# Optimization experiments

Measured on AMD Instinct MI355X. Metric: run time of the kernel, lower is better.

Reference implementation:

```python
"""Hybrid autoregressive decoder trunk, DEPTH layers.

Each layer has two sandwich-normalised sub-layers.
(1) Parallel-branch token mixing. h = RMSNorm(x) goes through ONE combined input projection whose columns are split among:
  A) HGRN2 gated linear recurrence (8 heads, key/state expansion 128, value 128), chunkwise form, with a per-layer lower-bounded forget gate and an output gate;
  B) multi-scale causal pooling (4 channel groups, trailing mean windows 2/4/8/16 minus the token), followed by a per-group linear map and a per-channel scale;
  C) differential attention (8 heads, two softmax maps per head with ALiBi and a learned lambda, sub-layer RMSNorm);
  plus three D_MODEL-wide sigmoid gate vectors.
  Each branch is projected to D_MODEL, the branches are merged as sum_k sigmoid(gate_k) * branch_k, and then one output projection is applied.
(2) SwiGLU FFN.
Each sub-layer is x <- x + RMSNorm_post(sublayer(RMSNorm_pre(x))).
Input x: (BATCH, SEQ, D_MODEL) float32. Output: (BATCH, SEQ, D_MODEL).
"""
import math
import jax
import jax.numpy as jnp
from jax import lax

D_MODEL = 4096
BATCH = 4
SEQ = 2048
DEPTH = 2

HG_HEADS = 8
HG_DK = 128
HG_DV = 128
HG_WIDTH = HG_HEADS * HG_DV
HG_CHUNK = 64
POOL_WINDOWS = (2, 4, 8, 16)
POOL_GROUPS = 4
POOL_GROUP_DIM = 256
POOL_WIDTH = POOL_GROUPS * POOL_GROUP_DIM
DA_HEADS = 8
DA_HEAD_DIM = 64
DA_VDIM = 2 * DA_HEAD_DIM
DA_WIDTH = DA_HEADS * DA_VDIM
Q_BLOCK = 128
N_BRANCH = 3
FFN_HIDDEN = -(-8 * D_MODEL // (3 * 256)) * 256
NORM_EPS = 1e-6

IN_SPLITS = (
    HG_HEADS * HG_DK,
    HG_HEADS * HG_DK,
    HG_WIDTH,
    HG_WIDTH,
    POOL_WIDTH,
    DA_HEADS * 2 * DA_HEAD_DIM,
    DA_HEADS * 2 * DA_HEAD_DIM,
    DA_WIDTH,
    N_BRANCH * D_MODEL,
)
IN_COLS = sum(IN_SPLITS)


def rms_norm(x, gain):
    xf = x.astype(jnp.float32)
    y = xf * lax.rsqrt(jnp.mean(xf * xf, axis=-1, keepdims=True) + NORM_EPS)
    return (y * gain.astype(jnp.float32)).astype(x.dtype)


def split_columns(proj):
    pieces, start = [], 0
    for size in IN_SPLITS:
        pieces.append(proj[..., start:start + size])
        start += size
    return pieces


def alibi_slopes(n_heads):
    return 2.0 ** (-8.0 * jnp.arange(1, n_heads + 1, dtype=jnp.float32) / n_heads)


def hgrn2_mixer(q, f_raw, v, g, lb, out_gain):
    """q, f_raw: (B,S,HG_HEADS*HG_DK); v, g: (B,S,HG_WIDTH); lb: (HG_HEADS*HG_DK,).
    S_t = diag(f_t) S_{t-1} + (1 - f_t) outer v_t ; o_t = S_t^T q_t, chunkwise."""
    B, S, _ = q.shape
    nc = S // HG_CHUNK
    f = lb.astype(jnp.float32) + (1.0 - lb.astype(jnp.float32)) * jax.nn.sigmoid(f_raw.astype(jnp.float32))
    log_f = jnp.log(f)
    k = 1.0 - f

    def to_chunks(t, d):
        return t.astype(jnp.float32).reshape(B, nc, HG_CHUNK, HG_HEADS, d).transpose(1, 0, 3, 2, 4)

    qc = to_chunks(q, HG_DK) * (HG_DK ** -0.5)
    kc = to_chunks(k, HG_DK)
    gc = to_chunks(log_f, HG_DK)
    vc = to_chunks(v, HG_DV)
    causal = jnp.tril(jnp.ones((HG_CHUNK, HG_CHUNK), dtype=bool))

    def chunk_step(state, inp):
        qb, kb, vb, gb = inp
        b = jnp.cumsum(gb, axis=2)
        o_inter = jnp.einsum('bhtk,bhkv->bhtv', qb * jnp.exp(b), state)
        diff = b[:, :, :, None, :] - b[:, :, None, :, :]
        decay = jnp.exp(jnp.where(causal[:, :, None], diff, -jnp.inf))
        scores = jnp.sum(qb[:, :, :, None, :] * kb[:, :, None, :, :] * decay, axis=-1)
        o_intra = jnp.einsum('bhts,bhsv->bhtv', scores, vb)
        b_last = b[:, :, -1:, :]
        new_state = jnp.exp(b_last[:, :, 0, :])[..., None] * state + jnp.einsum(
            'bhsk,bhsv->bhkv', kb * jnp.exp(b_last - b), vb)
        return new_state, o_inter + o_intra

    state0 = jnp.zeros((B, HG_HEADS, HG_DK, HG_DV), jnp.float32)
    _, o = lax.scan(chunk_step, state0, (qc, kc, vc, gc))
    o = o.transpose(1, 0, 3, 2, 4).reshape(B, S, HG_HEADS, HG_DV)
    o = o * lax.rsqrt(jnp.mean(o * o, axis=-1, keepdims=True) + NORM_EPS)
    o = o.reshape(B, S, HG_WIDTH) * out_gain.astype(jnp.float32)
    return (o * jax.nn.silu(g.astype(jnp.float32))).astype(q.dtype)


def pool_mixer(u, w_groups, scale):
    """u: (B,S,POOL_WIDTH). Per group: causal trailing mean over window w minus token."""
    B, S, _ = u.shape
    uf = u.astype(jnp.float32).reshape(B, S, POOL_GROUPS, POOL_GROUP_DIM)
    cs = jnp.concatenate([jnp.zeros((B, 1, POOL_GROUPS, POOL_GROUP_DIM), jnp.float32),
                          jnp.cumsum(uf, axis=1)], axis=1)
    t = jnp.arange(S)
    outs = []
    for j, w in enumerate(POOL_WINDOWS):
        start = jnp.maximum(t + 1 - w, 0)
        win_sum = cs[:, t + 1, j] - cs[:, start, j]
        count = (t + 1 - start).astype(jnp.float32)[None, :, None]
        outs.append(win_sum / count - uf[:, :, j])
    pooled = jnp.stack(outs, axis=2)
    mixed = jnp.einsum('bsgc,gcd->bsgd', pooled, w_groups.astype(jnp.float32))
    return (mixed.reshape(B, S, POOL_WIDTH) * scale.astype(jnp.float32)).astype(u.dtype)


def diff_attention(q, k, v, lam_params, subln_gain, lambda_init):
    """q, k: (B,S,DA_HEADS*2*DA_HEAD_DIM); v: (B,S,DA_WIDTH). Causal differential
    attention with ALiBi on both maps, swept over 128-query blocks."""
    B, S, _ = q.shape
    nb = S // Q_BLOCK
    qf = q.astype(jnp.float32).reshape(B, S, DA_HEADS, 2, DA_HEAD_DIM) * (DA_HEAD_DIM ** -0.5)
    kf = k.astype(jnp.float32).reshape(B, S, DA_HEADS, 2, DA_HEAD_DIM)
    vf = v.astype(jnp.float32).reshape(B, S, DA_HEADS, DA_VDIM)
    lp = lam_params.astype(jnp.float32)
    lam = jnp.exp(jnp.sum(lp[0] * lp[1])) - jnp.exp(jnp.sum(lp[2] * lp[3])) + lambda_init
    slopes = alibi_slopes(DA_HEADS)
    key_pos = jnp.arange(S)
    q_blocks = qf.reshape(B, nb, Q_BLOCK, DA_HEADS, 2, DA_HEAD_DIM).transpose(1, 0, 2, 3, 4, 5)

    def one_block(args):
        q_blk, blk = args
        q_pos = blk * Q_BLOCK + jnp.arange(Q_BLOCK)
        dist = (q_pos[:, None] - key_pos[None, :]).astype(jnp.float32)
        bias = -slopes[:, None, None] * dist
        s = jnp.einsum('bqhmd,bkhmd->bhmqk', q_blk, kf) + bias[None, :, None]
        s = jnp.where(dist >= 0, s, -jnp.inf)
        p = jax.nn.softmax(s, axis=-1)
        a = p[:, :, 0] - lam * p[:, :, 1]
        return jnp.einsum('bhqk,bkhv->bqhv', a, vf)

    o = lax.map(one_block, (q_blocks, jnp.arange(nb)))
    o = o.transpose(1, 0, 2, 3, 4).reshape(B, S, DA_HEADS, DA_VDIM)
    o = o * lax.rsqrt(jnp.mean(o * o, axis=-1, keepdims=True) + NORM_EPS) * subln_gain.astype(jnp.float32)
    o = o * (1.0 - lambda_init)
    return o.reshape(B, S, DA_WIDTH).astype(q.dtype)


def setup_inputs(seed: int = 0) -> dict:
    key = jax.random.key(seed)
    ks = jax.random.split(key, 20)
    L, D, F = DEPTH, D_MODEL, FFN_HIDDEN

    def nrm(k, shape, scale):
        return jax.random.normal(k, shape, jnp.float32) * scale

    def gain(k, shape):
        return 1.0 + 0.02 * jax.random.normal(k, shape, jnp.float32)

    return {
        "x": nrm(ks[0], (BATCH, SEQ, D), 1.0),
        "norm_mix_pre": gain(ks[1], (L, D)),
        "norm_mix_post": gain(ks[2], (L, D)),
        "norm_ffn_pre": gain(ks[3], (L, D)),
        "norm_ffn_post": gain(ks[4], (L, D)),
        "w_in": nrm(ks[5], (L, D, IN_COLS), D ** -0.5),
        "hgrn_lb_logits": nrm(ks[6], (L, HG_HEADS * HG_DK), 0.5),
        "hgrn_out_norm": gain(ks[7], (L, HG_WIDTH)),
        "pool_w": nrm(ks[8], (L, POOL_GROUPS, POOL_GROUP_DIM, POOL_GROUP_DIM), POOL_GROUP_DIM ** -0.5),
        "pool_scale": gain(ks[9], (L, POOL_WIDTH)),
        "diff_lambda": nrm(ks[10], (L, 4, DA_HEAD_DIM), 0.1),
        "diff_subln": gain(ks[11], (L, DA_VDIM)),
        "w_up_a": nrm(ks[12], (L, HG_WIDTH, D), HG_WIDTH ** -0.5),
        "w_up_b": nrm(ks[13], (L, POOL_WIDTH, D), POOL_WIDTH ** -0.5),
        "w_up_c": nrm(ks[14], (L, DA_WIDTH, D), DA_WIDTH ** -0.5),
        "w_out": nrm(ks[15], (L, D, D), D ** -0.5),
        "w_ffn_gate": nrm(ks[16], (L, D, F), D ** -0.5),
        "w_ffn_up": nrm(ks[17], (L, D, F), D ** -0.5),
        "w_ffn_down": nrm(ks[18], (L, F, D), F ** -0.5),
    }


def reference(x, norm_mix_pre, norm_mix_post, norm_ffn_pre, norm_ffn_post, w_in,
              hgrn_lb_logits, hgrn_out_norm, pool_w, pool_scale, diff_lambda, diff_subln,
              w_up_a, w_up_b, w_up_c, w_out, w_ffn_gate, w_ffn_up, w_ffn_down):
    B, S, D = x.shape
    lb_all = jnp.cumsum(jax.nn.softmax(hgrn_lb_logits.astype(jnp.float32), axis=0), axis=0)
    lb_all = lb_all - lb_all[0:1]
    for l in range(DEPTH):
        lambda_init = 0.8 - 0.6 * math.exp(-0.3 * l)
        h = rms_norm(x, norm_mix_pre[l])
        proj = h @ w_in[l]
        hq, hf, hv, hg, pu, dq, dk, dv, gate_logits = split_columns(proj)
        y_a = hgrn2_mixer(hq, hf, hv, hg, lb_all[l], hgrn_out_norm[l])
        y_b = pool_mixer(pu, pool_w[l], pool_scale[l])
        y_c = diff_attention(dq, dk, dv, diff_lambda[l], diff_subln[l], lambda_init)
        gates = jax.nn.sigmoid(gate_logits.astype(jnp.float32)).reshape(B, S, N_BRANCH, D)
        merged = (gates[:, :, 0] * (y_a @ w_up_a[l])
                  + gates[:, :, 1] * (y_b @ w_up_b[l])
                  + gates[:, :, 2] * (y_c @ w_up_c[l])).astype(x.dtype)
        x = x + rms_norm(merged @ w_out[l], norm_mix_post[l])
        h = rms_norm(x, norm_ffn_pre[l])
        ff = (jax.nn.silu(h @ w_ffn_gate[l]) * (h @ w_ffn_up[l])) @ w_ffn_down[l]
        x = x + rms_norm(ff, norm_ffn_post[l])
    return x
```

## Files before the change

kernel.hip:

```cpp
#include <hip/hip_runtime.h>
#include <hip/hip_bf16.h>
#include <cstdio>
#include <cstdint>
#include <cmath>

namespace pg8 {
#define PG8_LAS __attribute__((address_space(3)))
typedef unsigned short bf16_t;
typedef short bf16x8 __attribute__((ext_vector_type(8)));
typedef float f32x4 __attribute__((ext_vector_type(4)));
typedef float f32x2 __attribute__((ext_vector_type(2)));
typedef unsigned u32x4 __attribute__((ext_vector_type(4)));
typedef unsigned u32x2 __attribute__((ext_vector_type(2)));
constexpr int BM = 256, BK = 64, HALF = 128, HTB = HALF * BK * 2  , STAGE_BYTES = 8 * HTB, NXCD = 8, WGM = 8;

__host__ __device__ __forceinline__ int lds_byte(int r, int c) { const int st = (r >> 4) * 2 + (c >> 5), rr = r & 15, cc = c & 31, ob = rr * 64 + cc * 2; return st * 1024 + (ob ^ (((ob >> 9) & 1) << 5)); }
__host__ __device__ __forceinline__ void stage_rc(int b, int& R, int& C) { const int st = b / 1024, sb = b % 1024, swz = sb ^ (((sb >> 9) & 1) << 5); R = (st >> 1) * 16 + swz / 64; C = (st & 1) * 32 + (swz % 64) / 2; }
__host__ __device__ __forceinline__ int perm32(int rho) { const int n = rho >> 4, i = rho & 15; return 8 * (i >> 2) + 4 * n + (i & 3); }

struct Unit { int pm, pn, kind; const char* a; const char* b; };

struct TileOrder {
    int nM, nN, nwg, G, c;
    __device__ __forceinline__ void init(int nM_, int nN_, int G_, int c_) { nM = nM_; nN = nN_; nwg = nM * nN; G = G_; c = c_; }
// ... 376 lines not shown
constexpr int NWAVES = 8, NTHR = NWAVES * 64;
#ifndef MK_N_LAUNCHES
#define MK_N_LAUNCHES 1
#endif
constexpr int N_LAUNCHES = MK_N_LAUNCHES;

constexpr int BATCH = 4, SEQ = 2048, DM = 4096, DEPTH = 2, M = BATCH * SEQ;
constexpr int NCOL = 20480, FFN = 11008, NGU = 2 * FFN;
constexpr int C_HQ = 0, C_HF = 1024, C_HV = 2048, C_HG = 3072, C_PU = 4096, C_DQ = 5120, C_DK = 6144, C_DV = 7168, C_GATE = 8192;
constexpr float EPS = 1e-6f;
constexpr float QSCALE_HG = 0.08838834764831845f;
constexpr int PH_PER_LAYER = 10, NPHASES = 1 + PH_PER_LAYER * DEPTH;
static_assert(N_LAUNCHES == 1 || N_LAUNCHES == NPHASES, "MK_N_LAUNCHES must be 1 or 21");

constexpr size_t MiB = 1u << 20;
constexpr size_t WS_CTL = 0, CTL_ZERO_BYTES = 1 * MiB;
constexpr size_t WS_LB = 1 * MiB;
constexpr size_t WS_POOLW = 2 * MiB;
constexpr size_t WS_WUP = 4 * MiB;
constexpr size_t WS_WOUT = 52 * MiB;
constexpr size_t WS_WDN = 116 * MiB;
constexpr size_t WS_WIN = 288 * MiB;
constexpr size_t WS_WGU = 608 * MiB;
constexpr size_t WS_H = 952 * MiB;
constexpr size_t WS_PROJ = 1016 * MiB;
constexpr size_t WS_ATTO = 1336 * MiB;
constexpr size_t WS_Y = 1368 * MiB;
constexpr size_t WS_POOLED = 1416 * MiB;
constexpr size_t WS_MERGED = 1432 * MiB;
constexpr size_t WS_Z = 1496 * MiB;
constexpr size_t WS_HGL = 1624 * MiB;
constexpr size_t WS_HGS = 1688 * MiB;
constexpr size_t WS_HGD = 1752 * MiB;
constexpr size_t WS_END = 1753 * MiB;
static_assert(WS_WUP + (size_t)DEPTH * 3 * 4096 * 1024 * 2 <= WS_WOUT && WS_WOUT + (size_t)DEPTH * 4096 * 4096 * 2 <= WS_WDN && WS_WDN + (size_t)DEPTH * 4096 * FFN * 2 <= WS_WIN, "ws map 1");
static_assert(WS_WIN + (size_t)DEPTH * NCOL * 4096 * 2 <= WS_WGU && WS_WGU + (size_t)DEPTH * NGU * 4096 * 2 <= WS_H && WS_H + (size_t)M * DM * 2 <= WS_PROJ && WS_PROJ + (size_t)M * NCOL * 2 <= WS_ATTO, "ws map 2");
static_assert(WS_ATTO + (size_t)M * 2048 * 2 <= WS_Y && WS_Y + (size_t)3 * M * 1024 * 2 <= WS_POOLED && WS_POOLED + (size_t)M * 1024 * 2 <= WS_MERGED && WS_MERGED + (size_t)M * DM * 2 <= WS_Z && WS_Z + (size_t)M * DM * 4 <= WS_HGL, "ws map 3");
static_assert(WS_HGL + (size_t)1024 * 16384 * 4 <= WS_HGS && WS_HGS + (size_t)1024 * 16384 * 4 <= WS_HGD && WS_HGD + (size_t)1024 * 128 * 4 <= WS_END && (size_t)M * FFN * 2 <= (size_t)M * NCOL * 2, "ws map 4");
constexpr int CW_BAR = 4096;

constexpr int RING_OFF = 0, RING_BYTES = 131072;
constexpr int LDSCTL_OFF = RING_BYTES, MISC_OFF = LDSCTL_OFF + 320;
constexpr int LDS_BYTES = 147456;
static_assert(MISC_OFF + 128 <= LDS_BYTES, "LDS map");

#define GAS __attribute__((address_space(1)))
#define LAS __attribute__((address_space(3)))
typedef unsigned short bf16;
typedef unsigned v4u __attribute__((ext_vector_type(4)));
typedef unsigned v2u __attribute__((ext_vector_type(2)));
typedef float f32x4 __attribute__((ext_vector_type(4)));
typedef GAS unsigned gu32;
#define RLX_AGENT __ATOMIC_RELAXED, __HIP_MEMORY_SCOPE_AGENT
#define LDS_WAIT() asm volatile("s_waitcnt lgkmcnt(0)" ::: "memory")
#define VM_WAIT() asm volatile("s_waitcnt vmcnt(0)" ::: "memory")
__device__ __forceinline__ unsigned f2bf(float f) { unsigned u = __builtin_bit_cast(unsigned, f); return (u + 0x7fffu + ((u >> 16) & 1u)) >> 16; }
__device__ __forceinline__ unsigned pk2(float lo, float hi) { return f2bf(lo) | (f2bf(hi) << 16); }
__device__ __forceinline__ float bflo(unsigned w) { return __uint_as_float(w << 16); }
__device__ __forceinline__ float bfhi(unsigned w) { return __uint_as_float(w & 0xffff0000u); }
__device__ __forceinline__ void unpack8(const v4u w, float (&f)[8]) { f[0] = bflo(w.x); f[1] = bfhi(w.x); f[2] = bflo(w.y); f[3] = bfhi(w.y); f[4] = bflo(w.z); f[5] = bfhi(w.z); f[6] = bflo(w.w); f[7] = bfhi(w.w); }
__device__ __forceinline__ v4u pack8(const float (&f)[8]) { v4u w; w.x = pk2(f[0], f[1]); w.y = pk2(f[2], f[3]); w.z = pk2(f[4], f[5]); w.w = pk2(f[6], f[7]); return w; }
__device__ __forceinline__ float sigmoidf_(float z) { return 1.0f / (1.0f + __expf(-z)); }

#define XB_TMO      128
#define XB_XCNT(j)  (256  + 64 * (j))
#define XB_XSUB(j)  (1280 + 64 * (j))
#define XB_XGEN(j)  (2304 + 64 * (j))
#define XB_TOP      3328
#define XB_TOPGEN   3392
#define XCD_BAR_WORDS 3456
#define XB_SPIN_CAP (1u << 18)
// ... 77 lines not shown
__device__ __forceinline__ float wave_sum(float v) {
    v += xor_lane<1>(v); v += xor_lane<2>(v); v += xor_lane<4>(v); v += xor_lane<8>(v); v += xor_lane<16>(v); v += xor_lane<32>(v);
    return v;
}

__device__ __forceinline__ void p0_transpose_item(const float* W, int K, int N, bf16* WT, int drow0, LAS float* scr, int k0, int n0, int lane) {
#pragma unroll 8
    for (int i = 0; i < 32; ++i) { const int kk = 2 * i + (lane >> 5); scr[kk * 33 + (lane & 31)] = W[(size_t)(k0 + kk) * N + n0 + (lane & 31)]; }
    LDS_WAIT(); asm volatile("" ::: "memory");
    const int c = lane & 7;
#pragma unroll
    for (int j = 0; j < 4; ++j) { const int n = (lane >> 3) + 8 * j; const LAS float* s = scr + (8 * c) * 33 + n;
        v4u o; o.x = pk2(s[0 * 33], s[1 * 33]); o.y = pk2(s[2 * 33], s[3 * 33]); o.z = pk2(s[4 * 33], s[5 * 33]); o.w = pk2(s[6 * 33], s[7 * 33]);
        *(GAS v4u*)(WT + (size_t)(drow0 + n) * K + k0 + 8 * c) = o; }
    LDS_WAIT(); asm volatile("" ::: "memory");
}
__device__ __forceinline__ void rms_row_to_bf16(int lane, const float* xrow, const float* gain, bf16* orow) {
    const GAS f32x4* xr = (const GAS f32x4*)xrow + lane; const GAS f32x4* gr = (const GAS f32x4*)gain + lane;
    f32x4 v[16]; float s = 0.f;
#pragma unroll
    for (int j = 0; j < 16; ++j) { v[j] = xr[64 * j]; s += (v[j].x * v[j].x + v[j].y * v[j].y) + (v[j].z * v[j].z + v[j].w * v[j].w); }
    const float rstd = 1.0f / sqrtf(wave_sum(s) * (1.f / DM) + EPS);
    GAS v2u* o8 = (GAS v2u*)orow + lane;
#pragma unroll
    for (int j = 0; j < 16; ++j) { const f32x4 g = gr[64 * j]; v2u w; w.x = pk2(v[j].x * rstd * g.x, v[j].y * rstd * g.y); w.y = pk2(v[j].z * rstd * g.z, v[j].w * rstd * g.w); o8[64 * j] = w; }
}
#define AIN(A, i) ({ int i_ = (i); asm volatile("" : "+s"(i_)); (A).in[i_]; })
__device__ __forceinline__ void p0_prologue(Frame& F, const Args& A) {
    LAS float* scr = (LAS float*)(F.lds + RING_OFF + F.wave * 16384);
    const int gw = F.vcu * NWAVES + F.wave, NGW = F.G * NWAVES;
    constexpr int I_IN = (DM / 64) * (NCOL / 32), I_UP = (1024 / 64) * (DM / 32), I_OUT = (DM / 64) * (DM / 32), I_G = (DM / 64) * (FFN / 32), I_DN = (FFN / 64) * (DM / 32), I_PL = (256 / 64) * (256 / 32);
    constexpr int I_LAYER = I_IN + 3 * I_UP + I_OUT + 2 * I_G + I_DN + 4 * I_PL;
    for (int it = gw; it < DEPTH * I_LAYER; it += NGW) {
        const int l = it / I_LAYER; int r = it - l * I_LAYER;
        const float* W; bf16* WT; int K, N, mode = 0;
        if (r < I_IN) { W = AIN(A, I_WIN) + (size_t)l * DM * NCOL; K = DM; N = NCOL; WT = WSP(bf16, WS_WIN) + (size_t)l * NCOL * DM; }
        else if ((r -= I_IN) < 3 * I_UP) { const int j = r / I_UP; r -= j * I_UP; W = (j == 0 ? AIN(A, I_WUPA) : (j == 1 ? AIN(A, I_WUPB) : AIN(A, I_WUPC))) + (size_t)l * 1024 * DM; K = 1024; N = DM; WT = WSP(bf16, WS_WUP) + ((size_t)l * 3 + j) * DM * 1024; }
        else if ((r -= 3 * I_UP) < I_OUT) { W = AIN(A, I_WOUT) + (size_t)l * DM * DM; K = DM; N = DM; WT = WSP(bf16, WS_WOUT) + (size_t)l * DM * DM; }
        else if ((r -= I_OUT) < 2 * I_G) { const int j = r / I_G; r -= j * I_G; W = (j == 0 ? AIN(A, I_WGATE) : AIN(A, I_WFUP)) + (size_t)l * DM * FFN; K = DM; N = FFN; WT = WSP(bf16, WS_WGU) + (size_t)l * NGU * DM; mode = 1 + j; }
        else if ((r -= 2 * I_G) < I_DN) { W = AIN(A, I_WDOWN) + (size_t)l * FFN * DM; K = FFN; N = DM; WT = WSP(bf16, WS_WDN) + (size_t)l * DM * FFN; }
        else { r -= I_DN; const int g = r / I_PL; r -= g * I_PL; W = AIN(A, I_POOLW) + ((size_t)l * 4 + g) * 65536; K = 256; N = 256; WT = WSP(bf16, WS_POOLW) + ((size_t)l * 4 + g) * 65536; }
        const int nblk = N / 32, kb = r / nblk, nb = r - kb * nblk, n0 = 32 * nb;
        const int drow0 = (mode == 0) ? n0 : ((n0 >> 7) * 256 + (n0 & 127) + (mode == 2 ? 128 : 0));
        p0_transpose_item(W, K, N, WT, drow0, scr, 64 * kb, n0, F.lane);
    }
    if (blockIdx.x == 0) {
        for (int c = F.tid; c < 1024; c += NTHR) {
            float lg[DEPTH], mx = -INFINITY, den = 0.f;
#pragma unroll
            for (int l = 0; l < DEPTH; ++l) { lg[l] = AIN(A, I_LBLOG)[l * 1024 + c]; mx = fmaxf(mx, lg[l]); }
#pragma unroll
            for (int l = 0; l < DEPTH; ++l) { lg[l] = expf(lg[l] - mx); den += lg[l]; }
            float cum = 0.f;
#pragma unroll
            for (int l = 0; l < DEPTH; ++l) { if (l > 0) cum += lg[l] / den; WSP(float, WS_LB)[l * 1024 + c] = cum; }
        }
    }
    for (int m = gw; m < M; m += NGW) rms_row_to_bf16(F.lane, AIN(A, I_X) + (size_t)m * DM, AIN(A, I_NMPRE), WSP(bf16, WS_H) + (size_t)m * DM);
}

__device__ __forceinline__ void resnorm_phase(Frame& F, const float* xold, const float* gpost, const float* gnext) {
    const int gw = F.vcu * NWAVES + F.wave, NGW = F.G * NWAVES;
    for (int m = gw; m < M; m += NGW) {
        const GAS f32x4* zr = (const GAS f32x4*)(WSP(float, WS_Z) + (size_t)m * DM) + F.lane; const GAS f32x4* xr = (const GAS f32x4*)(xold + (size_t)m * DM) + F.lane;
        const GAS f32x4* gp = (const GAS f32x4*)gpost + F.lane;
        f32x4 v[16]; float s = 0.f;
#pragma unroll
        for (int j = 0; j < 16; ++j) { v[j] = zr[64 * j]; s += (v[j].x * v[j].x + v[j].y * v[j].y) + (v[j].z * v[j].z + v[j].w * v[j].w); }
        const float rz = 1.0f / sqrtf(wave_sum(s) * (1.f / DM) + EPS);
        float s2 = 0.f; GAS f32x4* orow = (GAS f32x4*)(F.out + (size_t)m * DM) + F.lane;
#pragma unroll
        for (int j = 0; j < 16; ++j) { const f32x4 x = xr[64 * j], g = gp[64 * j]; v[j] = x + v[j] * rz * g; s2 += (v[j].x * v[j].x + v[j].y * v[j].y) + (v[j].z * v[j].z + v[j].w * v[j].w); orow[64 * j] = v[j]; }
        if (gnext) {
            const float rx = 1.0f / sqrtf(wave_sum(s2) * (1.f / DM) + EPS);
            const GAS f32x4* gn = (const GAS f32x4*)gnext + F.lane; GAS v2u* o8 = (GAS v2u*)(WSP(bf16, WS_H) + (size_t)m * DM) + F.lane;
#pragma unroll
            for (int j = 0; j < 16; ++j) { const f32x4 g = gn[64 * j]; v2u w; w.x = pk2(v[j].x * rx * g.x, v[j].y * rx * g.y); w.y = pk2(v[j].z * rx * g.z, v[j].w * rx * g.w); o8[64 * j] = w; }
        }
    }
}
__device__ __forceinline__ void pooled_phase(Frame& F) {
    const int gt = F.vcu * NTHR + F.tid, NGT = F.G * NTHR;
    for (int it = gt; it < M * 128; it += NGT) {
        const int row = it >> 7, c8 = (it & 127) * 8, g = c8 >> 8, w = 2 << g, t = row & (SEQ - 1), cnt = (t + 1 < w) ? t + 1 : w;
        const bf16* p = WSP(bf16, WS_PROJ) + (size_t)row * NCOL + C_PU + c8;
        float cur[8], sum[8];
        unpack8(*(const GAS v4u*)p, cur);
#pragma unroll
        for (int j = 0; j < 8; ++j) sum[j] = cur[j];
        for (int i = 1; i < cnt; ++i) { float x[8]; unpack8(*(const GAS v4u*)(p - (size_t)i * NCOL), x);
#pragma unroll
            for (int j = 0; j < 8; ++j) sum[j] += x[j]; }
        const float inv = 1.0f / (float)cnt; float o[8];
#pragma unroll
        for (int j = 0; j < 8; ++j) o[j] = sum[j] * inv - cur[j];
        *(GAS v4u*)(WSP(bf16, WS_POOLED) + (size_t)row * 1024 + c8) = pack8(o);
    }
}
__device__ __forceinline__ void attn_combine_phase(Frame& F, const float* lp, const float* sub, float lambda_init) {
    const float lam = expf(wave_sum(lp[F.lane] * lp[64 + F.lane])) - expf(wave_sum(lp[128 + F.lane] * lp[192 + F.lane])) + lambda_init;
    bf16* yc = WSP(bf16, WS_Y) + (size_t)2 * M * 1024;
    const int gt = F.vcu * NTHR + F.tid, NGT = F.G * NTHR;
    for (int it = gt; it < M * 8 * 16; it += NGT) {
        const int l16 = it & 15, rh = it >> 4, h = rh & 7, row = rh >> 3, j = l16 >> 3, wcol = (l16 & 7) * 8;
        const bf16* o1 = WSP(bf16, WS_ATTO) + (size_t)row * 2048 + (h * 4 + j) * 64 + wcol;
        float a[8], b[8], d[8]; unpack8(*(const GAS v4u*)o1, a); unpack8(*(const GAS v4u*)(o1 + 128), b);
        float ss = 0.f;
#pragma unroll
        for (int k = 0; k < 8; ++k) { d[k] = a[k] - lam * b[k]; ss += d[k] * d[k]; }
        ss += xor_lane<1>(ss); ss += xor_lane<2>(ss); ss += xor_lane<4>(ss); ss += xor_lane<8>(ss);
// ... 179 lines not shown
                    pg8::u32x4 w; w.x = pg8::cvt_pk_bf16(v0[0], v0[1]); w.y = pg8::cvt_pk_bf16(v0[2], v0[3]); w.z = pg8::cvt_pk_bf16(v1[0], v1[1]); w.w = pg8::cvt_pk_bf16(v1[2], v1[3]);
                    *(pg8::u32x4*)(rowp + bj * 128) = w; } }
    }
};
struct EpiUp {
    static constexpr bool PERM = true; const bf16* gates; bf16* O;
    __device__ __forceinline__ bool keep(const pg8::Unit& u) const { return u.kind < 2; }
    __device__ __forceinline__ void operator()(pg8::f32x4 (&acc)[2][2][4][2], const pg8::Unit& u, int wr, int wc, int fr, int fq) const {
        const int row0 = u.pm * 256 + wr * 64 + fr, col0 = u.pn * 256 + wc * 32 + 8 * fq;
        if (u.kind < 2) {
#pragma unroll
            for (int ai = 0; ai < 2; ++ai)
#pragma unroll
                for (int m = 0; m < 4; ++m) { const bf16* gp = gates + (size_t)(row0 + ai * 128 + m * 16) * NCOL + (size_t)u.kind * DM + col0;
#pragma unroll
                    for (int bj = 0; bj < 2; ++bj) { float za[8], zb[8]; unpack8(*(const v4u*)(gp + bj * 128), za); unpack8(*(const v4u*)(gp + DM + bj * 128), zb);
#pragma unroll
                        for (int j = 0; j < 8; ++j) { const float r = (1.0f + __expf(-zb[j])) * pg8::fast_rcp(1.0f + __expf(-za[j])); acc[ai][bj][m][j >> 2][j & 3] *= r; } } }
        } else {
#pragma unroll
            for (int ai = 0; ai < 2; ++ai)
#pragma unroll
                for (int m = 0; m < 4; ++m) { const size_t row = (size_t)(row0 + ai * 128 + m * 16); const bf16* gp = gates + row * NCOL + (size_t)2 * DM + col0; bf16* rowp = O + row * DM + col0;
#pragma unroll
                    for (int bj = 0; bj < 2; ++bj) { float zc[8], o[8]; unpack8(*(const v4u*)(gp + bj * 128), zc);
#pragma unroll
                        for (int j = 0; j < 8; ++j) o[j] = acc[ai][bj][m][j >> 2][j & 3] * pg8::fast_rcp(1.0f + __expf(-zc[j]));
                        pg8::u32x4 w; w.x = pg8::cvt_pk_bf16(o[0], o[1]); w.y = pg8::cvt_pk_bf16(o[2], o[3]); w.z = pg8::cvt_pk_bf16(o[4], o[5]); w.w = pg8::cvt_pk_bf16(o[6], o[7]);
                        *(pg8::u32x4*)(rowp + bj * 128) = w; } }
        }
    }
};
struct EpiZ {
    static constexpr bool PERM = false; float* C;
    __device__ __forceinline__ bool keep(const pg8::Unit&) const { return false; }
    __device__ __forceinline__ void operator()(pg8::f32x4 (&acc)[2][2][4][2], const pg8::Unit& u, int wr, int wc, int fr, int fq) const {
        const int row0 = u.pm * 256 + wr * 64 + fr, col0 = u.pn * 256 + wc * 32 + 4 * fq;
#pragma unroll
        for (int ai = 0; ai < 2; ++ai)
#pragma unroll
            for (int m = 0; m < 4; ++m) { float* rowp = C + (size_t)(row0 + ai * 128 + m * 16) * DM + col0;
#pragma unroll
                for (int bj = 0; bj < 2; ++bj)
#pragma unroll
                    for (int n = 0; n < 2; ++n) *(pg8::f32x4*)(rowp + bj * 128 + n * 16) = acc[ai][bj][m][n]; }
    }
};
struct EpiSwiglu {
    static constexpr bool PERM = true; bf16* O;
    __device__ __forceinline__ bool keep(const pg8::Unit&) const { return false; }
    __device__ __forceinline__ void operator()(pg8::f32x4 (&acc)[2][2][4][2], const pg8::Unit& u, int wr, int wc, int fr, int fq) const {
        const int row0 = u.pm * 256 + wr * 64 + fr, col0 = u.pn * 128 + wc * 32 + 8 * fq;
#pragma unroll
        for (int ai = 0; ai < 2; ++ai)
#pragma unroll
            for (int m = 0; m < 4; ++m) { bf16* rowp = O + (size_t)(row0 + ai * 128 + m * 16) * FFN + col0; float o[8];
#pragma unroll
                for (int j = 0; j < 8; ++j) { const float g = acc[ai][0][m][j >> 2][j & 3], up = acc[ai][1][m][j >> 2][j & 3]; o[j] = g * pg8::fast_rcp(1.0f + __expf(-g)) * up; }
                pg8::u32x4 w; w.x = pg8::cvt_pk_bf16(o[0], o[1]); w.y = pg8::cvt_pk_bf16(o[2], o[3]); w.z = pg8::cvt_pk_bf16(o[4], o[5]); w.w = pg8::cvt_pk_bf16(o[6], o[7]);
                *(pg8::u32x4*)rowp = w; }
    }
};

#ifndef PH_ENABLE
#define PH_ENABLE 0xffff
#endif
#define PHE(b) ((PH_ENABLE >> (b)) & 1)
#ifndef PH_REPEAT
#define PH_REPEAT 0x0
#endif
#define PHR(b) ((PH_REPEAT >> (b)) & 1)
#define RUN(b, ...) do { if constexpr (PHE(b)) { __VA_ARGS__; } if constexpr (PHR(b)) { __syncthreads(); __VA_ARGS__; } } while (0)
#define IN(k) (lo <= (k) && (k) < hi)
#define PHASE_ENTER() do { int t_ = threadIdx.x, b_ = blockIdx.x, g_ = gridDim.x; unsigned char* w_ = args.ws; asm volatile("" : "+v"(t_), "+s"(w_), "+s"(b_), "+s"(g_)); F.tid = t_; F.lane = t_ & 63; F.wave = __builtin_amdgcn_readfirstlane(t_ >> 6); F.ws = w_; \
        bid = b_; F.G = g_; F.vcu = (g_ % 8 == 0) ? (b_ % 8) * (g_ / 8) + b_ / 8 : b_; } while (0)
#define INP(i) ({ int i_ = (i); asm volatile("" : "+s"(i_)); args.in[i_]; })
#define SEAM(k) do { if (N_LAUNCHES == 1 && IN(k) && IN((k) + 1)) { XcdBarrier b_ = bar; unsigned* p_ = bar.bar; asm volatile("" : "+s"(p_)); b_.bar = p_; xcd_barrier(b_); } } while (0)
template <int l> __device__ __forceinline__ void layer_program(Frame& F, const Args& args, const XcdBarrier& bar, const int lo, const int hi, unsigned char* lds) {
    int bid = (int)blockIdx.x;
        const int pb = 1 + PH_PER_LAYER * l;
        const float lambda_init = (l == 0) ? 0.2f : 0.35550906759f;
        if (IN(pb + 0)) { PHASE_ENTER();
            SchedPlain S; S.T.init(M / 256, NCOL / 256, F.G, bid); S.A = (const char*)WSP(bf16, WS_H); S.B = (const char*)(WSP(bf16, WS_WIN) + (size_t)l * NCOL * DM); S.ta = (size_t)256 * DM * 2; S.tb = (size_t)256 * DM * 2;
            EpiProj E{WSP(bf16, WS_PROJ)};
            RUN(1, pg8::gemm_phase<EpiProj, SchedPlain, true, true>(F.lds + RING_OFF, DM, DM, DM, S, E));
            SEAM(pb + 0);
        }
        if (IN(pb + 1)) { PHASE_ENTER();
            const attn_body::AttnTensors AT{(const attn_body::bf16*)(WSP(bf16, WS_PROJ) + C_DQ), (const attn_body::bf16*)(WSP(bf16, WS_PROJ) + C_DK), (const attn_body::bf16*)(WSP(bf16, WS_PROJ) + C_DV), (attn_body::bf16*)WSP(bf16, WS_ATTO)};
            const attn_body::StaticOrder S((int)F.G, bid);
            RUN(2, attn_body::attn_phase<attn_body::StaticOrder>((char*)lds + RING_OFF, AT, S));
            __syncthreads();
            RUN(3, for (int u = F.vcu; u < 1024; u += F.G) h1_unit(F, l, u); pooled_phase(F));
            SEAM(pb + 1);
        }
        if (IN(pb + 2)) { PHASE_ENTER();
            RUN(4, h2_phase(F); attn_combine_phase(F, INP(I_LAMBDA) + l * 256, INP(I_SUBLN) + l * 128, lambda_init));
            SchedPool S; S.G = F.G; S.c = bid; S.A = (const char*)WSP(bf16, WS_POOLED); S.B = (const char*)(WSP(bf16, WS_POOLW) + (size_t)l * 4 * 65536);
            EpiPool E{WSP(bf16, WS_Y) + (size_t)M * 1024, INP(I_POOLSC) + l * 1024};
            RUN(4, pg8::gemm_phase<EpiPool, SchedPool, true, true>(F.lds + RING_OFF, 256, 1024, 256, S, E));
            SEAM(pb + 2);
        }
        if (IN(pb + 3)) { PHASE_ENTER();
            RUN(5, for (int u = F.vcu; u < 1024; u += F.G) h3_unit(F, l, u, INP(I_HGNORM) + l * 1024));
            SEAM(pb + 3);
        }
        if (IN(pb + 4)) { PHASE_ENTER();
            SchedUp S; S.T.init(M / 256, DM / 256, F.G, bid); S.Y = (const char*)WSP(bf16, WS_Y); S.W = (const char*)(WSP(bf16, WS_WUP) + (size_t)l * 3 * DM * 1024);
            EpiUp E{WSP(bf16, WS_PROJ) + C_GATE, WSP(bf16, WS_MERGED)};
            RUN(6, pg8::gemm_phase<EpiUp, SchedUp, true, true>(F.lds + RING_OFF, 1024, 1024, 1024, S, E));
            SEAM(pb + 4);
        }
        if (IN(pb + 5)) { PHASE_ENTER();
            SchedPlain S; S.T.init(M / 256, DM / 256, F.G, bid); S.A = (const char*)WSP(bf16, WS_MERGED); S.B = (const char*)(WSP(bf16, WS_WOUT) + (size_t)l * DM * DM); S.ta = (size_t)256 * DM * 2; S.tb = (size_t)256 * DM * 2;
            EpiZ E{WSP(float, WS_Z)};
            RUN(7, pg8::gemm_phase<EpiZ, SchedPlain, true, true>(F.lds + RING_OFF, DM, DM, DM, S, E));
            SEAM(pb + 5);
        }
        if (IN(pb + 6)) { PHASE_ENTER();
            RUN(8, resnorm_phase(F, l == 0 ? INP(I_X) : (const float*)args.out, INP(I_NMPOST) + l * DM, INP(I_NFPRE) + l * DM));
            SEAM(pb + 6);
        }
        if (IN(pb + 7)) { PHASE_ENTER();
            SchedPlain S; S.T.init(M / 256, NGU / 256, F.G, bid); S.A = (const char*)WSP(bf16, WS_H); S.B = (const char*)(WSP(bf16, WS_WGU) + (size_t)l * NGU * DM); S.ta = (size_t)256 * DM * 2; S.tb = (size_t)256 * DM * 2;
            EpiSwiglu E{WSP(bf16, WS_PROJ)};
            RUN(9, pg8::gemm_phase<EpiSwiglu, SchedPlain, true, true>(F.lds + RING_OFF, DM, DM, DM, S, E));
            SEAM(pb + 7);
        }
        if (IN(pb + 8)) { PHASE_ENTER();
            SchedPlain S; S.T.init(M / 256, DM / 256, F.G, bid); S.A = (const char*)WSP(bf16, WS_PROJ); S.B = (const char*)(WSP(bf16, WS_WDN) + (size_t)l * DM * FFN); S.ta = (size_t)256 * FFN * 2; S.tb = (size_t)256 * FFN * 2;
            EpiZ E{WSP(float, WS_Z)};
            RUN(10, pg8::gemm_phase<EpiZ, SchedPlain, true, true>(F.lds + RING_OFF, FFN, FFN, FFN, S, E));
            SEAM(pb + 8);
        }
        if (IN(pb + 9)) { PHASE_ENTER();
            RUN(8, resnorm_phase(F, (const float*)args.out, INP(I_NFPOST) + l * DM, (l + 1 < DEPTH) ? INP(I_NMPRE) + (l + 1) * DM : nullptr));
            SEAM(pb + 9);
        }
    }
__global__ void __launch_bounds__(NTHR, 2) trunk_fwd(Args args) {
    extern __shared__ __attribute__((aligned(16))) unsigned char lds[];
    Frame F;
    F.lds = (LAS unsigned char*)lds;
    F.MISC = (volatile LAS unsigned*)(F.lds + MISC_OFF);
    F.tid = threadIdx.x; F.lane = F.tid & 63; F.wave = __builtin_amdgcn_readfirstlane(F.tid >> 6);
    F.G = gridDim.x; { const int bx = blockIdx.x; F.vcu = (F.G % 8 == 0) ? (bx % 8) * (F.G / 8) + bx / 8 : bx; }
    F.ws = args.ws; F.out = args.out;
    gu32* const ctl = (gu32*)(args.ws + WS_CTL);
    for (int u = F.tid; u < (LDS_BYTES - LDSCTL_OFF) / 4; u += NTHR) ((LAS unsigned*)(F.lds + LDSCTL_OFF))[u] = 0u;
    __syncthreads();
    XcdBarrier bar; bar.bar = (unsigned*)(ctl + CW_BAR); bar.x = 0; bar.st = nullptr;
    if (N_LAUNCHES == 1) bar = xcd_barrier_post((unsigned*)(ctl + CW_BAR), F.MISC + 8);
    const int lo = args.ph_lo, hi = args.ph_hi;
    int bid = (int)blockIdx.x;

    if (IN(0)) { PHASE_ENTER(); RUN(0, p0_prologue(F, args)); SEAM(0); }

    layer_program<0>(F, args, bar, lo, hi, lds);
    layer_program<1>(F, args, bar, lo, hi, lds);
#undef IN
#undef SEAM
#undef PHASE_ENTER
#undef INP
}

extern "C" void kernel_launch(void* const* d_in, const int* in_sizes, int n_in, void* d_out, int out_size, void* d_ws, size_t ws_size, hipStream_t stream) {
    static int grid = 0;
    if (grid == 0) {
        if (n_in != 19 || in_sizes[0] != M * DM || out_size != M * DM || ws_size < WS_END) { fprintf(stderr, "kernel_launch: built for 19 inputs, x and out of %d floats, >= %zu bytes of workspace; got n_in %d, in0 %d, out %d, ws %zu; nothing launched\n", M * DM, (size_t)WS_END, n_in, n_in > 0 ? in_sizes[0] : -1, out_size, ws_size); grid = -1; return; }
// ... 22 lines not shown
```

Baseline: 7.984 ms.

## Store GEMM outputs and residual stream in bf16, reorder weight prep

The Z outputs of the out-projection and FFN-down GEMMs are now written as bf16 with a permuted epilogue instead of fp32. The residual stream between sub-layers now lives in bf16 workspace buffers (XB/XC), and only the final output is written in fp32. This cuts memory traffic in the residual-norm phases and the GEMM epilogues, at the cost of lower precision in the residual accumulation. The prologue weight-transpose loop also now goes in reverse layer order with the FFN weights first, and an optional double barrier is added under a phase flag.

```diff
diff --git a/kernel.hip b/kernel.hip
--- a/kernel.hip
+++ b/kernel.hip
@@ -432,11 +432,12 @@
 constexpr size_t WS_HGL = 1624 * MiB;
 constexpr size_t WS_HGS = 1688 * MiB;
 constexpr size_t WS_HGD = 1752 * MiB;
-constexpr size_t WS_END = 1753 * MiB;
+constexpr size_t WS_XB = 1560 * MiB, WS_XC = 1753 * MiB;
+constexpr size_t WS_END = 1817 * MiB;
 static_assert(WS_WUP + (size_t)DEPTH * 3 * 4096 * 1024 * 2 <= WS_WOUT && WS_WOUT + (size_t)DEPTH * 4096 * 4096 * 2 <= WS_WDN && WS_WDN + (size_t)DEPTH * 4096 * FFN * 2 <= WS_WIN, "ws map 1");
 static_assert(WS_WIN + (size_t)DEPTH * NCOL * 4096 * 2 <= WS_WGU && WS_WGU + (size_t)DEPTH * NGU * 4096 * 2 <= WS_H && WS_H + (size_t)M * DM * 2 <= WS_PROJ && WS_PROJ + (size_t)M * NCOL * 2 <= WS_ATTO, "ws map 2");
-static_assert(WS_ATTO + (size_t)M * 2048 * 2 <= WS_Y && WS_Y + (size_t)3 * M * 1024 * 2 <= WS_POOLED && WS_POOLED + (size_t)M * 1024 * 2 <= WS_MERGED && WS_MERGED + (size_t)M * DM * 2 <= WS_Z && WS_Z + (size_t)M * DM * 4 <= WS_HGL, "ws map 3");
-static_assert(WS_HGL + (size_t)1024 * 16384 * 4 <= WS_HGS && WS_HGS + (size_t)1024 * 16384 * 4 <= WS_HGD && WS_HGD + (size_t)1024 * 128 * 4 <= WS_END && (size_t)M * FFN * 2 <= (size_t)M * NCOL * 2, "ws map 4");
+static_assert(WS_ATTO + (size_t)M * 2048 * 2 <= WS_Y && WS_Y + (size_t)3 * M * 1024 * 2 <= WS_POOLED && WS_POOLED + (size_t)M * 1024 * 2 <= WS_MERGED && WS_MERGED + (size_t)M * DM * 2 <= WS_Z && WS_Z + (size_t)M * DM * 2 <= WS_XB && WS_XB + (size_t)M * DM * 2 <= WS_HGL, "ws map 3");
+static_assert(WS_HGL + (size_t)1024 * 16384 * 4 <= WS_HGS && WS_HGS + (size_t)1024 * 16384 * 4 <= WS_HGD && WS_HGD + (size_t)1024 * 128 * 4 <= WS_XC && WS_XC + (size_t)M * DM * 2 <= WS_END && (size_t)M * FFN * 2 <= (size_t)M * NCOL * 2, "ws map 4");
 constexpr int CW_BAR = 4096;
 
 constexpr int RING_OFF = 0, RING_BYTES = 131072;
@@ -580,14 +581,14 @@
     constexpr int I_IN = (DM / 64) * (NCOL / 32), I_UP = (1024 / 64) * (DM / 32), I_OUT = (DM / 64) * (DM / 32), I_G = (DM / 64) * (FFN / 32), I_DN = (FFN / 64) * (DM / 32), I_PL = (256 / 64) * (256 / 32);
     constexpr int I_LAYER = I_IN + 3 * I_UP + I_OUT + 2 * I_G + I_DN + 4 * I_PL;
     for (int it = gw; it < DEPTH * I_LAYER; it += NGW) {
-        const int l = it / I_LAYER; int r = it - l * I_LAYER;
+        const int l = (DEPTH - 1) - it / I_LAYER; int r = it % I_LAYER;
         const float* W; bf16* WT; int K, N, mode = 0;
-        if (r < I_IN) { W = AIN(A, I_WIN) + (size_t)l * DM * NCOL; K = DM; N = NCOL; WT = WSP(bf16, WS_WIN) + (size_t)l * NCOL * DM; }
-        else if ((r -= I_IN) < 3 * I_UP) { const int j = r / I_UP; r -= j * I_UP; W = (j == 0 ? AIN(A, I_WUPA) : (j == 1 ? AIN(A, I_WUPB) : AIN(A, I_WUPC))) + (size_t)l * 1024 * DM; K = 1024; N = DM; WT = WSP(bf16, WS_WUP) + ((size_t)l * 3 + j) * DM * 1024; }
-        else if ((r -= 3 * I_UP) < I_OUT) { W = AIN(A, I_WOUT) + (size_t)l * DM * DM; K = DM; N = DM; WT = WSP(bf16, WS_WOUT) + (size_t)l * DM * DM; }
-        else if ((r -= I_OUT) < 2 * I_G) { const int j = r / I_G; r -= j * I_G; W = (j == 0 ? AIN(A, I_WGATE) : AIN(A, I_WFUP)) + (size_t)l * DM * FFN; K = DM; N = FFN; WT = WSP(bf16, WS_WGU) + (size_t)l * NGU * DM; mode = 1 + j; }
-        else if ((r -= 2 * I_G) < I_DN) { W = AIN(A, I_WDOWN) + (size_t)l * FFN * DM; K = FFN; N = DM; WT = WSP(bf16, WS_WDN) + (size_t)l * DM * FFN; }
-        else { r -= I_DN; const int g = r / I_PL; r -= g * I_PL; W = AIN(A, I_POOLW) + ((size_t)l * 4 + g) * 65536; K = 256; N = 256; WT = WSP(bf16, WS_POOLW) + ((size_t)l * 4 + g) * 65536; }
+        if (r < I_DN) { W = AIN(A, I_WDOWN) + (size_t)l * FFN * DM; K = FFN; N = DM; WT = WSP(bf16, WS_WDN) + (size_t)l * DM * FFN; }
+        else if ((r -= I_DN) < 2 * I_G) { const int j = r / I_G; r -= j * I_G; W = (j == 0 ? AIN(A, I_WGATE) : AIN(A, I_WFUP)) + (size_t)l * DM * FFN; K = DM; N = FFN; WT = WSP(bf16, WS_WGU) + (size_t)l * NGU * DM; mode = 1 + j; }
+        else if ((r -= 2 * I_G) < I_OUT) { W = AIN(A, I_WOUT) + (size_t)l * DM * DM; K = DM; N = DM; WT = WSP(bf16, WS_WOUT) + (size_t)l * DM * DM; }
+        else if ((r -= I_OUT) < 3 * I_UP) { const int j = r / I_UP; r -= j * I_UP; W = (j == 0 ? AIN(A, I_WUPA) : (j == 1 ? AIN(A, I_WUPB) : AIN(A, I_WUPC))) + (size_t)l * 1024 * DM; K = 1024; N = DM; WT = WSP(bf16, WS_WUP) + ((size_t)l * 3 + j) * DM * 1024; }
+        else if ((r -= 3 * I_UP) < 4 * I_PL) { const int g = r / I_PL; r -= g * I_PL; W = AIN(A, I_POOLW) + ((size_t)l * 4 + g) * 65536; K = 256; N = 256; WT = WSP(bf16, WS_POOLW) + ((size_t)l * 4 + g) * 65536; }
+        else { r -= 4 * I_PL; W = AIN(A, I_WIN) + (size_t)l * DM * NCOL; K = DM; N = NCOL; WT = WSP(bf16, WS_WIN) + (size_t)l * NCOL * DM; }
         const int nblk = N / 32, kb = r / nblk, nb = r - kb * nblk, n0 = 32 * nb;
         const int drow0 = (mode == 0) ? n0 : ((n0 >> 7) * 256 + (n0 & 127) + (mode == 2 ? 128 : 0));
         p0_transpose_item(W, K, N, WT, drow0, scr, 64 * kb, n0, F.lane);
@@ -607,23 +608,35 @@
     for (int m = gw; m < M; m += NGW) rms_row_to_bf16(F.lane, AIN(A, I_X) + (size_t)m * DM, AIN(A, I_NMPRE), WSP(bf16, WS_H) + (size_t)m * DM);
 }
 
-__device__ __forceinline__ void resnorm_phase(Frame& F, const float* xold, const float* gpost, const float* gnext) {
+template <bool XIN_F32, bool XOUT_F32>
+__device__ __forceinline__ void resnorm_phase(Frame& F, const void* xold, void* xnew, const float* gpost, const float* gnext) {
     const int gw = F.vcu * NWAVES + F.wave, NGW = F.G * NWAVES;
     for (int m = gw; m < M; m += NGW) {
-        const GAS f32x4* zr = (const GAS f32x4*)(WSP(float, WS_Z) + (size_t)m * DM) + F.lane; const GAS f32x4* xr = (const GAS f32x4*)(xold + (size_t)m * DM) + F.lane;
-        const GAS f32x4* gp = (const GAS f32x4*)gpost + F.lane;
-        f32x4 v[16]; float s = 0.f;
-#pragma unroll
-        for (int j = 0; j < 16; ++j) { v[j] = zr[64 * j]; s += (v[j].x * v[j].x + v[j].y * v[j].y) + (v[j].z * v[j].z + v[j].w * v[j].w); }
+        const GAS v4u* zr = (const GAS v4u*)(WSP(bf16, WS_Z) + (size_t)m * DM) + F.lane;
+        float v[8][8]; float s = 0.f;
+#pragma unroll
+        for (int j = 0; j < 8; ++j) { unpack8(zr[64 * j], v[j]);
+#pragma unroll
+            for (int k = 0; k < 8; ++k) s += v[j][k] * v[j][k]; }
         const float rz = 1.0f / sqrtf(wave_sum(s) * (1.f / DM) + EPS);
-        float s2 = 0.f; GAS f32x4* orow = (GAS f32x4*)(F.out + (size_t)m * DM) + F.lane;
-#pragma unroll
-        for (int j = 0; j < 16; ++j) { const f32x4 x = xr[64 * j], g = gp[64 * j]; v[j] = x + v[j] * rz * g; s2 += (v[j].x * v[j].x + v[j].y * v[j].y) + (v[j].z * v[j].z + v[j].w * v[j].w); orow[64 * j] = v[j]; }
+        float s2 = 0.f;
+#pragma unroll
+        for (int j = 0; j < 8; ++j) { float x[8];
+            if constexpr (XIN_F32) { const GAS f32x4* xr = (const GAS f32x4*)((const float*)xold + (size_t)m * DM) + 2 * F.lane + 128 * j; const f32x4 a = xr[0], b = xr[1]; x[0] = a.x; x[1] = a.y; x[2] = a.z; x[3] = a.w; x[4] = b.x; x[5] = b.y; x[6] = b.z; x[7] = b.w; }
+            else unpack8(*((const GAS v4u*)((const bf16*)xold + (size_t)m * DM) + F.lane + 64 * j), x);
+            const GAS f32x4* gp = (const GAS f32x4*)gpost + 2 * F.lane + 128 * j; const f32x4 g0 = gp[0], g1 = gp[1];
+            const float g[8] = {g0.x, g0.y, g0.z, g0.w, g1.x, g1.y, g1.z, g1.w};
+#pragma unroll
+            for (int k = 0; k < 8; ++k) { v[j][k] = x[k] + v[j][k] * rz * g[k]; s2 += v[j][k] * v[j][k]; }
+            if constexpr (XOUT_F32) { GAS f32x4* orow = (GAS f32x4*)((float*)xnew + (size_t)m * DM) + 2 * F.lane + 128 * j; orow[0] = (f32x4){v[j][0], v[j][1], v[j][2], v[j][3]}; orow[1] = (f32x4){v[j][4], v[j][5], v[j][6], v[j][7]}; }
+            else *((GAS v4u*)((bf16*)xnew + (size_t)m * DM) + F.lane + 64 * j) = pack8(v[j]); }
         if (gnext) {
             const float rx = 1.0f / sqrtf(wave_sum(s2) * (1.f / DM) + EPS);
-            const GAS f32x4* gn = (const GAS f32x4*)gnext + F.lane; GAS v2u* o8 = (GAS v2u*)(WSP(bf16, WS_H) + (size_t)m * DM) + F.lane;
-#pragma unroll
-            for (int j = 0; j < 16; ++j) { const f32x4 g = gn[64 * j]; v2u w; w.x = pk2(v[j].x * rx * g.x, v[j].y * rx * g.y); w.y = pk2(v[j].z * rx * g.z, v[j].w * rx * g.w); o8[64 * j] = w; }
+            GAS v4u* ho = (GAS v4u*)(WSP(bf16, WS_H) + (size_t)m * DM) + F.lane;
+#pragma unroll
+            for (int j = 0; j < 8; ++j) { const GAS f32x4* gn = (const GAS f32x4*)gnext + 2 * F.lane + 128 * j; const f32x4 g0 = gn[0], g1 = gn[1]; float o[8];
+                o[0] = v[j][0] * rx * g0.x; o[1] = v[j][1] * rx * g0.y; o[2] = v[j][2] * rx * g0.z; o[3] = v[j][3] * rx * g0.w; o[4] = v[j][4] * rx * g1.x; o[5] = v[j][5] * rx * g1.y; o[6] = v[j][6] * rx * g1.z; o[7] = v[j][7] * rx * g1.w;
+                ho[64 * j] = pack8(o); }
         }
     }
 }
@@ -869,18 +882,18 @@
     }
 };
 struct EpiZ {
-    static constexpr bool PERM = false; float* C;
+    static constexpr bool PERM = true; bf16* C;
     __device__ __forceinline__ bool keep(const pg8::Unit&) const { return false; }
     __device__ __forceinline__ void operator()(pg8::f32x4 (&acc)[2][2][4][2], const pg8::Unit& u, int wr, int wc, int fr, int fq) const {
-        const int row0 = u.pm * 256 + wr * 64 + fr, col0 = u.pn * 256 + wc * 32 + 4 * fq;
+        const int row0 = u.pm * 256 + wr * 64 + fr, col0 = u.pn * 256 + wc * 32 + 8 * fq;
 #pragma unroll
         for (int ai = 0; ai < 2; ++ai)
 #pragma unroll
-            for (int m = 0; m < 4; ++m) { float* rowp = C + (size_t)(row0 + ai * 128 + m * 16) * DM + col0;
-#pragma unroll
-                for (int bj = 0; bj < 2; ++bj)
-#pragma unroll
-                    for (int n = 0; n < 2; ++n) *(pg8::f32x4*)(rowp + bj * 128 + n * 16) = acc[ai][bj][m][n]; }
+            for (int m = 0; m < 4; ++m) { bf16* rowp = C + (size_t)(row0 + ai * 128 + m * 16) * DM + col0;
+#pragma unroll
+                for (int bj = 0; bj < 2; ++bj) { const pg8::f32x4 v0 = acc[ai][bj][m][0], v1 = acc[ai][bj][m][1];
+                    pg8::u32x4 w; w.x = pg8::cvt_pk_bf16(v0[0], v0[1]); w.y = pg8::cvt_pk_bf16(v0[2], v0[3]); w.z = pg8::cvt_pk_bf16(v1[0], v1[1]); w.w = pg8::cvt_pk_bf16(v1[2], v1[3]);
+                    *(pg8::u32x4*)(rowp + bj * 128) = w; } }
     }
 };
 struct EpiSwiglu {
@@ -912,7 +925,7 @@
 #define PHASE_ENTER() do { int t_ = threadIdx.x, b_ = blockIdx.x, g_ = gridDim.x; unsigned char* w_ = args.ws; asm volatile("" : "+v"(t_), "+s"(w_), "+s"(b_), "+s"(g_)); F.tid = t_; F.lane = t_ & 63; F.wave = __builtin_amdgcn_readfirstlane(t_ >> 6); F.ws = w_; \
         bid = b_; F.G = g_; F.vcu = (g_ % 8 == 0) ? (b_ % 8) * (g_ / 8) + b_ / 8 : b_; } while (0)
 #define INP(i) ({ int i_ = (i); asm volatile("" : "+s"(i_)); args.in[i_]; })
-#define SEAM(k) do { if (N_LAUNCHES == 1 && IN(k) && IN((k) + 1)) { XcdBarrier b_ = bar; unsigned* p_ = bar.bar; asm volatile("" : "+s"(p_)); b_.bar = p_; xcd_barrier(b_); } } while (0)
+#define SEAM(k) do { if (N_LAUNCHES == 1 && IN(k) && IN((k) + 1)) { XcdBarrier b_ = bar; unsigned* p_ = bar.bar; asm volatile("" : "+s"(p_)); b_.bar = p_; xcd_barrier(b_); if constexpr (PHR(15)) xcd_barrier(b_); } } while (0)
 template <int l> __device__ __forceinline__ void layer_program(Frame& F, const Args& args, const XcdBarrier& bar, const int lo, const int hi, unsigned char* lds) {
     int bid = (int)blockIdx.x;
         const int pb = 1 + PH_PER_LAYER * l;
@@ -950,12 +963,13 @@
         }
         if (IN(pb + 5)) { PHASE_ENTER();
             SchedPlain S; S.T.init(M / 256, DM / 256, F.G, bid); S.A = (const char*)WSP(bf16, WS_MERGED); S.B = (const char*)(WSP(bf16, WS_WOUT) + (size_t)l * DM * DM); S.ta = (size_t)256 * DM * 2; S.tb = (size_t)256 * DM * 2;
-            EpiZ E{WSP(float, WS_Z)};
+            EpiZ E{WSP(bf16, WS_Z)};
             RUN(7, pg8::gemm_phase<EpiZ, SchedPlain, true, true>(F.lds + RING_OFF, DM, DM, DM, S, E));
             SEAM(pb + 5);
         }
         if (IN(pb + 6)) { PHASE_ENTER();
-            RUN(8, resnorm_phase(F, l == 0 ? INP(I_X) : (const float*)args.out, INP(I_NMPOST) + l * DM, INP(I_NFPRE) + l * DM));
+            if constexpr (l == 0) RUN(8, resnorm_phase<true, false>(F, INP(I_X), WSP(bf16, WS_XB), INP(I_NMPOST) + l * DM, INP(I_NFPRE) + l * DM));
+            else RUN(8, resnorm_phase<false, false>(F, WSP(bf16, WS_XC), WSP(bf16, WS_XB), INP(I_NMPOST) + l * DM, INP(I_NFPRE) + l * DM));
             SEAM(pb + 6);
         }
         if (IN(pb + 7)) { PHASE_ENTER();
@@ -966,12 +980,13 @@
         }
         if (IN(pb + 8)) { PHASE_ENTER();
             SchedPlain S; S.T.init(M / 256, DM / 256, F.G, bid); S.A = (const char*)WSP(bf16, WS_PROJ); S.B = (const char*)(WSP(bf16, WS_WDN) + (size_t)l * DM * FFN); S.ta = (size_t)256 * FFN * 2; S.tb = (size_t)256 * FFN * 2;
-            EpiZ E{WSP(float, WS_Z)};
+            EpiZ E{WSP(bf16, WS_Z)};
             RUN(10, pg8::gemm_phase<EpiZ, SchedPlain, true, true>(F.lds + RING_OFF, FFN, FFN, FFN, S, E));
             SEAM(pb + 8);
         }
         if (IN(pb + 9)) { PHASE_ENTER();
-            RUN(8, resnorm_phase(F, (const float*)args.out, INP(I_NFPOST) + l * DM, (l + 1 < DEPTH) ? INP(I_NMPRE) + (l + 1) * DM : nullptr));
+            if constexpr (l + 1 < DEPTH) RUN(8, resnorm_phase<false, false>(F, WSP(bf16, WS_XB), WSP(bf16, WS_XC), INP(I_NFPOST) + l * DM, INP(I_NMPRE) + (l + 1) * DM));
+            else RUN(8, resnorm_phase<false, true>(F, WSP(bf16, WS_XB), args.out, INP(I_NFPOST) + l * DM, (const float*)nullptr));
             SEAM(pb + 9);
         }
     }
```

Result: faster. 7.812 ms (-2.2%).
